# Kernel tuning notes

Measured on AMD Instinct MI355X. Metric: run time of the kernel, lower is better.

Reference implementation:

```python
"""Hybrid decoder layer with two parallel causal token mixers on one RMS-normalised input.
Branch A: dilated sliding-window attention (LongNet-style mixture of dilations (128,1),(512,4),(2048,16)) with a shared T5 relative-position bias.
Branch B: chunkwise-parallel mLSTM matrix memory (xLSTM).
Both branches come from one combined input projection, each has a SiLU gate path, each is projected to D_MODEL,
merged by per-channel sigmoid gates, then one output projection, residual add, final RMSNorm.
Input x: (BATCH, SEQ, D_MODEL) float32. Output: (BATCH, SEQ, D_MODEL).
"""
import math
import jax
import jax.numpy as jnp
from jax import lax

D_MODEL = 1024
BATCH = 8
SEQ = 4096
DEPTH = 1

A_HEADS = 16
A_HEAD_DIM = 64
A_WIDTH = A_HEADS * A_HEAD_DIM
DILATED_PATTERNS = ((128, 1), (512, 4), (2048, 16))
N_BUCKETS = 32
MAX_EXACT = N_BUCKETS // 2
MAX_DISTANCE = 2048
M_HEADS = 4
M_WIDTH = 2 * D_MODEL
M_HEAD_DIM = M_WIDTH // M_HEADS
CONV_K = 4
QKV_BLOCK = 4
CHUNK = 64
EPS = 1e-6
N_IN = 4 * A_WIDTH + 3 * M_WIDTH + 2 * D_MODEL
SPLIT_POINTS = (A_WIDTH, 2 * A_WIDTH, 3 * A_WIDTH, 4 * A_WIDTH, 4 * A_WIDTH + M_WIDTH, 4 * A_WIDTH + 2 * M_WIDTH, 4 * A_WIDTH + 3 * M_WIDTH)


def rmsnorm(x, g):
    xf = x.astype(jnp.float32)
    y = xf * lax.rsqrt(jnp.mean(xf * xf, axis=-1, keepdims=True) + EPS)
    return (y * g.astype(jnp.float32)).astype(x.dtype)


def t5_bucket(dist):
    large = MAX_EXACT + (jnp.log(jnp.maximum(dist, MAX_EXACT).astype(jnp.float32) / MAX_EXACT)
                         / math.log(MAX_DISTANCE / MAX_EXACT) * (N_BUCKETS - MAX_EXACT)).astype(jnp.int32)
    return jnp.where(dist < MAX_EXACT, dist, jnp.minimum(large, N_BUCKETS - 1))


def dilated_band_attention(q, k, v, rel_bias, window, dilation):
    '''Query t attends to t, t-d, t-2d, ..., t-window. Keys are gathered by stride d
    (residue-major reshape), giving a band of window//d steps on each stride-d subsequence.
    Returns per-position output (B,S,H,dh), row max (B,S,H) and softmax denominator (B,S,H).'''
    B, S, H, dh = q.shape
    band = window // dilation
    span = band * dilation
    s_pad = -(-S // span) * span
    L = s_pad // dilation
    nb = L // band

    def to_blocks(t):
        t = jnp.pad(t, ((0, 0), (0, s_pad - S), (0, 0), (0, 0)))
        t = t.reshape(B, L, dilation, H, dh).transpose(0, 2, 3, 1, 4)
        return t.reshape(B, dilation, H, nb, band, dh)

    def with_prev(t):
        prev = jnp.pad(t, ((0, 0), (0, 0), (0, 0), (1, 0), (0, 0), (0, 0)))[:, :, :, :-1]
        return jnp.concatenate([prev, t], axis=4)

    qb = to_blocks(q)
    kc = with_prev(to_blocks(k))
    vc = with_prev(to_blocks(v))
    logits = jnp.einsum('brhnqc,brhnkc->brhnqk', qb, kc, preferred_element_type=jnp.float32) * (dh ** -0.5)
    qi = jnp.arange(band)[:, None]
    kj = jnp.arange(2 * band)[None, :]
    delta = qi + band - kj
    bias = rel_bias.astype(jnp.float32)[t5_bucket(jnp.clip(delta, 0, band) * dilation)]
    bias = jnp.transpose(bias, (2, 0, 1))[:, None]
    key_pos = jnp.arange(nb)[:, None, None] * band + kj[None] - band
    valid = (delta >= 0) & (delta <= band) & (key_pos >= 0)
    logits = jnp.where(valid, logits + bias, -jnp.inf)
    m = jnp.max(logits, axis=-1)
    p = jnp.exp(logits - m[..., None])
    s = jnp.sum(p, axis=-1)
    o = jnp.einsum('brhnqk,brhnkc->brhnqc', p, vc.astype(jnp.float32)) / s[..., None]

    def from_blocks(t):
        t = t.reshape((B, dilation, H, L) + t.shape[5:])
        t = jnp.moveaxis(t, 3, 1)
        return t.reshape((B, s_pad, H) + t.shape[4:])[:, :S]

    return from_blocks(o), from_blocks(m), from_blocks(s)


def dilated_attention(q, k, v, rel_bias):
    B, S, H, dh = q.shape
    outs = [dilated_band_attention(q, k, v, rel_bias, w, d) for (w, d) in DILATED_PATTERNS]
    o = jnp.stack([t[0] for t in outs])
    m = jnp.stack([t[1] for t in outs])
    s = jnp.stack([t[2] for t in outs])
    wgt = jnp.exp(m - jnp.max(m, axis=0, keepdims=True)) * s
    out = jnp.sum(wgt[..., None] * o, axis=0) / jnp.sum(wgt, axis=0)[..., None]
    return out.reshape(B, S, H * dh)


def causal_depthwise_conv(x, w, b):
    S = x.shape[1]
    xp = jnp.pad(x, ((0, 0), (CONV_K - 1, 0), (0, 0)))
    y = b
    for tap in range(CONV_K):
        y = y + xp[:, tap:tap + S] * w[tap]
    return y


def block_diag_proj(x, w):
    B, S, C = x.shape
    return jnp.einsum('bsgi,gio->bsgo', x.reshape(B, S, C // QKV_BLOCK, QKV_BLOCK), w).reshape(B, S, C)


def mlstm_chunkwise(q, k, v, li, lf):
    '''Stabilised mLSTM: C_t = f_t C_{t-1} + i_t v_t k_t^T, n_t = f_t n_{t-1} + i_t k_t,
    h_t = (C_t q_t) / max(|n_t . q_t|, 1), i_t = exp(li_t), f_t = exp(lf_t), running-max stabiliser m.
    q, k, v: (B,S,H,dh); li, lf: (B,S,H). Returns (B,S,H,dh) float32.'''
    B, S, H, dh = q.shape
    nc = S // CHUNK

    def chunks(t):
        t = t.astype(jnp.float32).reshape((B, nc, CHUNK, H) + t.shape[3:])
        return jnp.moveaxis(jnp.moveaxis(t, 1, 0), 3, 2)

    qc, kc, vc = chunks(q), chunks(k) * (dh ** -0.5), chunks(v)
    lic, lfc = chunks(li), chunks(lf)
    tril = jnp.tril(jnp.ones((CHUNK, CHUNK), dtype=bool))

    def step(carry, xs):
        C, n, m = carry
        qt, kt, vt, it, ft = xs
        b = jnp.cumsum(ft, axis=-1)
        g = b[..., -1]
        D = jnp.where(tril, b[..., :, None] - b[..., None, :] + it[..., None, :], -jnp.inf)
        inter = b + m[..., None]
        m_t = jnp.maximum(inter, jnp.max(D, axis=-1))
        qk = jnp.einsum('bhtd,bhsd->bhts', qt, kt) * jnp.exp(D - m_t[..., None])
        w_inter = jnp.exp(inter - m_t)
        num = w_inter[..., None] * jnp.einsum('bhtd,bhde->bhte', qt, C) + jnp.einsum('bhts,bhse->bhte', qk, vt)
        den = w_inter * jnp.einsum('bhtd,bhd->bht', qt, n) + jnp.sum(qk, axis=-1)
        h = num / jnp.maximum(jnp.abs(den), jnp.exp(-m_t))[..., None]
        to_end = g[..., None] - b + it
        m_new = jnp.maximum(g + m, jnp.max(to_end, axis=-1))
        w_s = jnp.exp(to_end - m_new[..., None])
        decay = jnp.exp(g + m - m_new)
        C_new = decay[..., None, None] * C + jnp.einsum('bhsd,bhse->bhde', kt * w_s[..., None], vt)
        n_new = decay[..., None] * n + jnp.einsum('bhs,bhsd->bhd', w_s, kt)
        return (C_new, n_new, m_new), h

    init = (jnp.zeros((B, H, dh, dh), jnp.float32), jnp.zeros((B, H, dh), jnp.float32), jnp.zeros((B, H), jnp.float32))
    _, h = lax.scan(step, init, (qc, kc, vc, lic, lfc))
    return jnp.transpose(h, (1, 0, 3, 2, 4)).reshape(B, S, H, dh)


def mlstm_branch(x_m, z_m, o_m, conv_w, conv_b, wq, wk, wv, w_if, b_if, head_norm_g, skip):
    B, S, _ = x_m.shape
    x_c = jax.nn.silu(causal_depthwise_conv(x_m, conv_w, conv_b))
    q = block_diag_proj(x_c, wq)
    k = block_diag_proj(x_c, wk)
    v = block_diag_proj(x_m, wv)
    gate_pre = (jnp.concatenate([q, k, v], axis=-1) @ w_if + b_if).astype(jnp.float32)
    li = gate_pre[..., :M_HEADS]
    lf = jax.nn.log_sigmoid(gate_pre[..., M_HEADS:])
    heads = lambda t: t.reshape(B, S, M_HEADS, M_HEAD_DIM)
    h = mlstm_chunkwise(heads(q), heads(k), heads(v), li, lf)
    h = jax.nn.sigmoid(heads(o_m).astype(jnp.float32)) * h
    mu = jnp.mean(h, axis=-1, keepdims=True)
    var = jnp.mean(jnp.square(h - mu), axis=-1, keepdims=True)
    h = (h - mu) * lax.rsqrt(var + EPS) * head_norm_g.astype(jnp.float32).reshape(M_HEADS, M_HEAD_DIM)
    h = h.reshape(B, S, M_WIDTH) + skip * x_c
    return h * jax.nn.silu(z_m)


def setup_inputs(seed: int = 0) -> dict:
    key = jax.random.key(seed)
    ks = jax.random.split(key, 20)
    nrm = lambda k, shape, scale: jax.random.normal(k, shape, jnp.float32) * scale
    n_blocks = M_WIDTH // QKV_BLOCK
    x = nrm(ks[0], (BATCH, SEQ, D_MODEL), 1.0)
    norm_in_g = 1.0 + nrm(ks[1], (DEPTH, D_MODEL), 0.02)
    w_in = nrm(ks[2], (DEPTH, D_MODEL, N_IN), D_MODEL ** -0.5)
    gate_b = nrm(ks[3], (DEPTH, 2 * D_MODEL), 0.01)
    conv_w = nrm(ks[4], (DEPTH, CONV_K, M_WIDTH), CONV_K ** -0.5)
    conv_b = nrm(ks[5], (DEPTH, M_WIDTH), 0.01)
    wq_m = nrm(ks[6], (DEPTH, n_blocks, QKV_BLOCK, QKV_BLOCK), QKV_BLOCK ** -0.5)
    wk_m = nrm(ks[7], (DEPTH, n_blocks, QKV_BLOCK, QKV_BLOCK), QKV_BLOCK ** -0.5)
    wv_m = nrm(ks[8], (DEPTH, n_blocks, QKV_BLOCK, QKV_BLOCK), QKV_BLOCK ** -0.5)
    w_if = nrm(ks[9], (DEPTH, 3 * M_WIDTH, 2 * M_HEADS), (3 * M_WIDTH) ** -0.5)
    b_if = jnp.concatenate([nrm(ks[10], (DEPTH, M_HEADS), 0.1),
                            jnp.linspace(3.0, 6.0, M_HEADS)[None] + nrm(ks[11], (DEPTH, M_HEADS), 0.01)], axis=-1)
    head_norm_g = 1.0 + nrm(ks[12], (DEPTH, M_WIDTH), 0.02)
    skip_m = 1.0 + nrm(ks[13], (DEPTH, M_WIDTH), 0.02)
    w_pa = nrm(ks[14], (DEPTH, A_WIDTH, D_MODEL), A_WIDTH ** -0.5)
    w_pb = nrm(ks[15], (DEPTH, M_WIDTH, D_MODEL), M_WIDTH ** -0.5)
    w_out = nrm(ks[16], (DEPTH, D_MODEL, D_MODEL), D_MODEL ** -0.5)
    rel_bias = nrm(ks[17], (N_BUCKETS, A_HEADS), 0.3)
    norm_out_g = 1.0 + nrm(ks[18], (D_MODEL,), 0.02)
    return {'x': x, 'norm_in_g': norm_in_g, 'w_in': w_in, 'gate_b': gate_b, 'conv_w': conv_w, 'conv_b': conv_b,
            'wq_m': wq_m, 'wk_m': wk_m, 'wv_m': wv_m, 'w_if': w_if, 'b_if': b_if, 'head_norm_g': head_norm_g,
            'skip_m': skip_m, 'w_pa': w_pa, 'w_pb': w_pb, 'w_out': w_out, 'rel_bias': rel_bias, 'norm_out_g': norm_out_g}


def reference(x, norm_in_g, w_in, gate_b, conv_w, conv_b, wq_m, wk_m, wv_m, w_if, b_if, head_norm_g,
              skip_m, w_pa, w_pb, w_out, rel_bias, norm_out_g):
    B, S, _ = x.shape
    h = x
    for layer in range(DEPTH):
        xn = rmsnorm(h, norm_in_g[layer])
        proj = xn @ w_in[layer]
        q_a, k_a, v_a, z_a, x_m, z_m, o_m, gates = jnp.split(proj, SPLIT_POINTS, axis=-1)
        to_heads = lambda t: t.reshape(B, S, A_HEADS, A_HEAD_DIM)
        y_a = dilated_attention(to_heads(q_a), to_heads(k_a), to_heads(v_a), rel_bias)
        y_a = (y_a * jax.nn.silu(z_a)) @ w_pa[layer]
        y_m = mlstm_branch(x_m, z_m, o_m, conv_w[layer], conv_b[layer], wq_m[layer], wk_m[layer], wv_m[layer],
                           w_if[layer], b_if[layer], head_norm_g[layer], skip_m[layer]) @ w_pb[layer]
        g = jax.nn.sigmoid(gates.astype(jnp.float32) + gate_b[layer])
        g_a, g_m = jnp.split(g, 2, axis=-1)
        merged = g_a * y_a + g_m * y_m
        h = h + (merged @ w_out[layer]).astype(h.dtype)
    return rmsnorm(h, norm_out_g)
```

## Files before the change

kernel.hip:

```cpp
#define MK_ONE_LAUNCH 1
#include <hip/hip_runtime.h>
#include <hip/hip_cooperative_groups.h>
#include <cstdio>
#include <cstdint>
namespace cg = cooperative_groups;
#define LAS __attribute__((address_space(3)))
#define GAS __attribute__((address_space(1)))
typedef unsigned short bf16;
typedef unsigned v4u __attribute__((ext_vector_type(4)));
typedef unsigned v2u __attribute__((ext_vector_type(2)));
typedef float f32x4 __attribute__((ext_vector_type(4)));
typedef float f32x16 __attribute__((ext_vector_type(16)));
typedef short bf16x8 __attribute__((ext_vector_type(8)));
typedef short s16x4 __attribute__((ext_vector_type(4)));
typedef float f32x2_t __attribute__((ext_vector_type(2)));
typedef __bf16 bf16x2_t __attribute__((ext_vector_type(2)));

constexpr int NWAVES = 8, NTHR = 512;
constexpr int BATCH = 8, SEQ = 4096, DM = 1024, MTOK = BATCH * SEQ;
constexpr int AH = 16, AHD = 64, AW = 1024;
constexpr int MH = 4, MHD = 512, MW = 2048;
constexpr int NIN = 12288;
constexpr int C_QA = 0, C_KA = 1024, C_VA = 2048, C_ZA = 3072, C_XM = 4096, C_ZM = 6144, C_OM = 8192, C_G = 10240;
constexpr int CHUNK = 64, NCHUNK = SEQ / CHUNK;
// ... 18 lines not shown
constexpr size_t WS_R2 = 366 * MiB;
constexpr size_t WS_S = 494 * MiB;
constexpr size_t WS_END = 512 * MiB;
constexpr size_t WS_QA = 238 * MiB, WS_KA = 302 * MiB, WS_VA = 366 * MiB;
constexpr size_t WS_O1 = 430 * MiB;
constexpr size_t WS_A1 = 238 * MiB;
constexpr size_t WS_G = 302 * MiB;
constexpr size_t WS_MRG = 430 * MiB;
constexpr int TAB_WC = 0;
constexpr int TAB_WM = 2048 * 8;
constexpr int TAB_G = 2 * 2048 * 8;
constexpr int TAB_BIAS = TAB_G + 512 * 16;
constexpr int TAB_END = TAB_BIAS + 3 * 16 * 132;

__device__ const unsigned char BUCKET[3][132] = {
 {0,1,2,3,4,5,6,7,8,9,10,11,12,13,14,15,16,16,16,16,16,16,17,17,17,17,17,17,17,17,18,18,18,18,18,18,18,18,18,18,19,19,19,19,19,19,19,19,19,19,19,19,19,19,20,20,20,20,20,20,20,20,20,20,20,20,20,20,20,20,20,20,20,21,21,21,21,21,21,21,21,21,21,21,21,21,21,21,21,21,21,21,21,21,21,21,21,21,21,22,22,22,22,22,22,22,22,22,22,22,22,22,22,22,22,22,22,22,22,22,22,22,22,22,22,22,22,22,22,0,0,0},
 {0,4,8,12,16,16,17,17,18,18,19,19,19,19,20,20,20,20,20,21,21,21,21,21,21,22,22,22,22,22,22,22,22,22,23,23,23,23,23,23,23,23,23,23,23,23,24,24,24,24,24,24,24,24,24,24,24,24,24,24,24,24,25,25,25,25,25,25,25,25,25,25,25,25,25,25,25,25,25,25,25,25,25,26,26,26,26,26,26,26,26,26,26,26,26,26,26,26,26,26,26,26,26,26,26,26,26,26,26,26,26,26,26,27,27,27,27,27,27,27,27,27,27,27,27,27,27,27,27,0,0,0},
 {0,16,18,19,20,21,21,22,22,23,23,23,24,24,24,24,25,25,25,25,25,26,26,26,26,26,26,26,26,27,27,27,27,27,27,27,27,27,27,28,28,28,28,28,28,28,28,28,28,28,28,28,29,29,29,29,29,29,29,29,29,29,29,29,29,29,29,29,29,29,30,30,30,30,30,30,30,30,30,30,30,30,30,30,30,30,30,30,30,30,30,30,30,30,30,31,31,31,31,31,31,31,31,31,31,31,31,31,31,31,31,31,31,31,31,31,31,31,31,31,31,31,31,31,31,31,31,31,31,0,0,0}};

#define DI __device__ __forceinline__
DI unsigned pk2(float lo, float hi) { f32x2_t v = {lo, hi}; bf16x2_t b = __builtin_convertvector(v, bf16x2_t); return __builtin_bit_cast(unsigned, b); }
DI float bflo(unsigned u) { return __uint_as_float(u << 16); }
DI float bfhi(unsigned u) { return __uint_as_float(u & 0xffff0000u); }
DI float sigmoidf_(float x) { return 1.0f / (1.0f + __expf(-x)); }
DI float siluf_(float x) { return x / (1.0f + __expf(-x)); }
DI float wave_sum(float v) {
#pragma unroll
    for (int o = 1; o < 64; o <<= 1) v += __shfl_xor(v, o);
    return v;
}
DI int wg_tid(int wv) { return wv * 64 + (int)__builtin_amdgcn_mbcnt_hi(~0u, __builtin_amdgcn_mbcnt_lo(~0u, 0u)); }
DI int wg_tid_local(int wv) { int z; asm volatile("v_mov_b32 %0, 0" : "=v"(z)); return wv * 64 + (int)__builtin_amdgcn_mbcnt_hi(~0u, __builtin_amdgcn_mbcnt_lo(~0u, (unsigned)z)); }
DI float dot2bf(unsigned a, unsigned b, float acc) { return __builtin_amdgcn_fdot2_f32_bf16(__builtin_bit_cast(bf16x2_t, a), __builtin_bit_cast(bf16x2_t, b), acc, false); }
DI float bperm(float v, int srclane) { return __int_as_float(__builtin_amdgcn_ds_bpermute(srclane << 2, __float_as_int(v))); }
DI int crow(int r, int hi) { return (r & 3) + 8 * (r >> 2) + 4 * hi; }
#define MFMA32(a, b, c) __builtin_amdgcn_mfma_f32_32x32x16_bf16((a), (b), (c), 0, 0, 0)
DI s16x4 tr_read(const LAS unsigned char* p) { return __builtin_bit_cast(s16x4, __builtin_amdgcn_ds_read_tr16_b64_v4i16((LAS s16x4*)p)); }
DI bf16x8 cat8(s16x4 lo, s16x4 hi) { return __builtin_shufflevector(lo, hi, 0, 1, 2, 3, 4, 5, 6, 7); }
DI bf16x8 pack8(float a0, float a1, float a2, float a3, float a4, float a5, float a6, float a7) {
    v4u p; p.x = pk2(a0, a1); p.y = pk2(a2, a3); p.z = pk2(a4, a5); p.w = pk2(a6, a7); return __builtin_bit_cast(bf16x8, p);
}
namespace pg8 {
#define PG8_LAS __attribute__((address_space(3)))
typedef unsigned short bf16_t;
typedef short bf16x8 __attribute__((ext_vector_type(8)));
typedef float f32x4 __attribute__((ext_vector_type(4)));
typedef unsigned u32x4 __attribute__((ext_vector_type(4)));
constexpr int BM = 256, BK = 64, HALF = 128, HTB = HALF * BK * 2  , STAGE_BYTES = 8 * HTB, NXCD = 8, WGM = 8;
// ... 28 lines not shown
        _Pragma("unroll") for (int m = 0; m < 4; ++m) \
        _Pragma("unroll") for (int bj = 0; bj < 2; ++bj) store8(row0 + ai * HALF + m * 16, col0 + bj * HALF, acc[ai][bj][m][0], acc[ai][bj][m][1]); \
    }
DI ::v4u pack_bf16x8(f32x4 v0, f32x4 v1) { ::v4u w; w.x = ::pk2(v0[0], v0[1]); w.y = ::pk2(v0[2], v0[3]); w.z = ::pk2(v1[0], v1[1]); w.w = ::pk2(v1[2], v1[3]); return w; }
DI void unpack_bf16x8(::v4u w, f32x4& v0, f32x4& v1) { v0 = (f32x4){::bflo(w.x), ::bfhi(w.x), ::bflo(w.y), ::bfhi(w.y)}; v1 = (f32x4){::bflo(w.z), ::bfhi(w.z), ::bflo(w.w), ::bfhi(w.w)}; }

struct EpiXM {
    bf16_t* xm; bf16_t* halo;
    DI void store8(int row, int col, f32x4 v0, f32x4 v1) const {
        const ::v4u w = pack_bf16x8(v0, v1);
        *(::v4u*)(xm + (size_t)row * 2048 + col) = w;
        const int r = row & 63;
        if (r >= 61) *(::v4u*)(halo + ((size_t)(row >> 6) * 3 + (r - 61)) * 2048 + col) = w;
    }
    EPI_OPERATOR
};
struct EpiSig {
    bf16_t* out; int ldc; const float* bias;
    DI void store8(int row, int col, f32x4 v0, f32x4 v1) const {
        if (bias) { v0 += *(const f32x4*)(bias + col); v1 += *(const f32x4*)(bias + col + 4); }
#pragma unroll
        for (int i = 0; i < 4; ++i) { v0[i] = ::sigmoidf_(v0[i]); v1[i] = ::sigmoidf_(v1[i]); }
        *(::v4u*)(out + (size_t)row * ldc + col) = pack_bf16x8(v0, v1);
    }
    EPI_OPERATOR
};
struct EpiZM {
    bf16_t* buf;
    DI void store8(int row, int col, f32x4 v0, f32x4 v1) const {
        ::v4u* p = (::v4u*)(buf + (size_t)row * 2048 + col);
        f32x4 h0, h1; unpack_bf16x8(*p, h0, h1);
#pragma unroll
        for (int i = 0; i < 4; ++i) { h0[i] *= ::siluf_(v0[i]); h1[i] *= ::siluf_(v1[i]); }
        *p = pack_bf16x8(h0, h1);
    }
    EPI_OPERATOR
};
struct EpiQKV {
    bf16_t* q; size_t stride;
    DI void store8(int row, int col, f32x4 v0, f32x4 v1) const {
        const int t = col >> 10, c = col & 1023;
        bf16_t* base = q + (size_t)t * stride;
        if (t == 0) { v0 *= ::QSCALE; v1 *= ::QSCALE; }
        *(::v4u*)(base + (size_t)row * 1024 + c) = pack_bf16x8(v0, v1);
    }
    EPI_OPERATOR
};
struct EpiZA {
    const bf16_t* o0; const bf16_t* o1; const bf16_t* o2; const float* st; bf16_t* a1;
    DI void store8(int row, int col, f32x4 v0, f32x4 v1) const {
        const int head = col >> 6;
        const ::f32x2_t s0 = *(const ::f32x2_t*)(st + ((size_t)(0 * ::MTOK + row) * 16 + head) * 2);
        const ::f32x2_t s1 = *(const ::f32x2_t*)(st + ((size_t)(1 * ::MTOK + row) * 16 + head) * 2);
        const ::f32x2_t s2 = *(const ::f32x2_t*)(st + ((size_t)(2 * ::MTOK + row) * 16 + head) * 2);
        const float mx = fmaxf(s0.x, fmaxf(s1.x, s2.x));
        float w0 = __builtin_amdgcn_exp2f(s0.x - mx) * s0.y, w1 = __builtin_amdgcn_exp2f(s1.x - mx) * s1.y, w2 = __builtin_amdgcn_exp2f(s2.x - mx) * s2.y;
        const float inv = 1.0f / (w0 + w1 + w2); w0 *= inv; w1 *= inv; w2 *= inv;
        const size_t off = (size_t)row * 1024 + col;
        f32x4 a0, a1v, b0, b1, c0, c1;
        unpack_bf16x8(*(const ::v4u*)(o0 + off), a0, a1v); unpack_bf16x8(*(const ::v4u*)(o1 + off), b0, b1); unpack_bf16x8(*(const ::v4u*)(o2 + off), c0, c1);
        f32x4 r0 = a0 * w0 + b0 * w1 + c0 * w2, r1 = a1v * w0 + b1 * w1 + c1 * w2;
#pragma unroll
        for (int i = 0; i < 4; ++i) { r0[i] *= ::siluf_(v0[i]); r1[i] *= ::siluf_(v1[i]); }
        *(::v4u*)(a1 + off) = pack_bf16x8(r0, r1);
    }
    EPI_OPERATOR
};
struct EpiYA {
    bf16_t* g;
    DI void store8(int row, int col, f32x4 v0, f32x4 v1) const {
        ::v4u* p = (::v4u*)(g + (size_t)row * 2048 + col);
        f32x4 h0, h1; unpack_bf16x8(*p, h0, h1);
        *p = pack_bf16x8(h0 * v0, h1 * v1);
    }
    EPI_OPERATOR
};
struct EpiYM {
    const bf16_t* g; bf16_t* mrg;
    DI void store8(int row, int col, f32x4 v0, f32x4 v1) const {
        f32x4 t0, t1, g0, g1;
        unpack_bf16x8(*(const ::v4u*)(g + (size_t)row * 2048 + col), t0, t1);
        unpack_bf16x8(*(const ::v4u*)(g + (size_t)row * 2048 + 1024 + col), g0, g1);
        *(::v4u*)(mrg + (size_t)row * 1024 + col) = pack_bf16x8(t0 + g0 * v0, t1 + g1 * v1);
    }
    EPI_OPERATOR
};
struct EpiOut {
    const float* x; float* out;
    DI void store8(int row, int col, f32x4 v0, f32x4 v1) const {
        const size_t off = (size_t)row * 1024 + col;
        *(f32x4*)(out + off) = *(const f32x4*)(x + off) + v0;
        *(f32x4*)(out + off + 4) = *(const f32x4*)(x + off + 4) + v1;
    }
    EPI_OPERATOR
};
}
namespace pg8 {
template <class Epi, class Sched, bool ALIGN_EPI = false, bool SP2 = false>
__device__ __forceinline__ void gemm_phase(PG8_LAS unsigned char* lds, const Gemm g, const Sched& S, const Epi& E, const int tid_in) {
    const int tid = tid_in, wid = __builtin_amdgcn_readfirstlane(tid >> 6), lane = tid & 63, wr = wid >> 2, wc = wid & 3, fr = lane & 15, fq = lane >> 4;
    const int K = g.K, nt = K / BK;
    unsigned voffA[2], voffB[2];
#pragma unroll
    for (int i = 0; i < 2; ++i) { int R, C; stage_rc(tid * 16 + i * 8192, R, C); const int Rb = Epi::PERM ? ((R & ~31) + perm32(R & 31)) : R;
        voffA[i] = (unsigned)(R * K + C) * 2u; voffB[i] = (unsigned)(Rb * K + C) * 2u; }
    const size_t kstep = (size_t)(BK * 2);
    const size_t hstep = (size_t)HALF * K * 2;
    const size_t tstep = 2 * hstep;
    const unsigned ldsw = (unsigned)wid * 1024u;
    const int aoff = lds_byte(wr * 64 + fr, fq * 8), boff = lds_byte(wc * 32 + fr, fq * 8);
#define PG8_SA(b, h) (((b) * 2 + (h)) * HTB)
#define PG8_SB(b, h) ((4 + (b) * 2 + (h)) * HTB)
#define PG8_STAGE(bufoff, gbase, voff) do { _Pragma("unroll") for (int _i = 0; _i < 2; ++_i) \
        __builtin_amdgcn_global_load_lds((const unsigned*)((const char*)(gbase) + (voff)[_i]), (PG8_LAS unsigned*)(lds + (bufoff) + ldsw + _i * 8192), 16, 0, 0); } while (0)
#define PG8_LDA(dst, b, h) do { _Pragma("unroll") for (int m = 0; m < 4; ++m) _Pragma("unroll") for (int k = 0; k < 2; ++k) dst[m][k] = *(const PG8_LAS bf16x8*)(lds + PG8_SA(b, h) + aoff + m * 2048 + k * 1024); } while (0)
// ... 181 lines not shown
            }
        }
        mx = fmaxf(mx, bperm(mx, lane ^ 32));
        float lsum = 0.f;
#pragma unroll
        for (int kt = 0; kt < 5; ++kt)
#pragma unroll
            for (int rr = 0; rr < 16; ++rr) { const float e = __builtin_amdgcn_exp2f(st[kt][rr] - mx); st[kt][rr] = e; lsum += e; }
        lsum += bperm(lsum, lane ^ 32);
        f32x16 o[2]; o[0] = (f32x16){}; o[1] = (f32x16){};
#pragma unroll
        for (int kt = 0; kt < 5; ++kt)
#pragma unroll
            for (int s2 = 0; s2 < 2; ++s2) {
                const bf16x8 pb = pack8(st[kt][8 * s2 + 0], st[kt][8 * s2 + 1], st[kt][8 * s2 + 2], st[kt][8 * s2 + 3], st[kt][8 * s2 + 4], st[kt][8 * s2 + 5], st[kt][8 * s2 + 6], st[kt][8 * s2 + 7]);
                const int jrow = 32 * w + 32 * kt + 16 * s2 + 4 * hi + q4;
#pragma unroll
                for (int dt = 0; dt < 2; ++dt) {
                    const LAS unsigned char* a0 = lds + V_OFF + jrow * KP + (32 * dt + 16 * gidx + 4 * p4) * 2;
                    const bf16x8 va = cat8(tr_read(a0), tr_read(a0 + 8 * KP));
                    o[dt] = MFMA32(va, pb, o[dt]);
                }
            }
        const float inv = 1.0f / lsum;
        bf16* orow = (d.p == 0 ? T.Oa : T.Ob + (size_t)(d.p - 1) * MTOK * AW) + qrow * 1024 + d.h * 64;
#pragma unroll
        for (int dt = 0; dt < 2; ++dt)
#pragma unroll
            for (int g4 = 0; g4 < 4; ++g4) {
                v2u wv_; wv_.x = pk2(o[dt][4 * g4] * inv, o[dt][4 * g4 + 1] * inv); wv_.y = pk2(o[dt][4 * g4 + 2] * inv, o[dt][4 * g4 + 3] * inv);
                *(v2u*)(orow + 32 * dt + 8 * g4 + 4 * hi) = wv_;
            }
        if (hi == 0) { f32x2_t sv = {mx, lsum}; *(f32x2_t*)(T.st + ((size_t)d.p * MTOK + qrow) * 32 + d.h * 2) = sv; }
        __syncthreads();
    }
}
}
namespace mpre {
constexpr int TP = 144;
constexpr int XC_OFF = 0, XM_OFF = 256 * TP, QT_OFF = 2 * 256 * TP, W_OFF = 3 * 256 * TP;
constexpr int RED_OFF = 0, GRED_OFF = 4 * 4096;
constexpr int WCV_OFF = W_OFF, WCB_OFF = WCV_OFF + 8192, WG_OFF = WCB_OFF + 2048, WGC_OFF = WG_OFF + 8192, WGM_OFF = WGC_OFF + 8192, LDS_BYTES = WGM_OFF + 8192;
struct Tensors { const bf16* xm; const bf16* halo; bf16* kimg; bf16* vimg; bf16* qimg; float* gp; bf16* S; const float* convw; const float* convb; const bf16* WcT; const bf16* WmT; const float* G; };

DI void phase(LAS unsigned char* lds, const Tensors& T, int G, int blk, int wv) {
    const int tid_ = wg_tid_local(wv);
    const int tid = tid_, lane = tid & 63, l31 = lane & 31, hi = lane >> 5, w = __builtin_amdgcn_readfirstlane(tid >> 6);
// ... 368 lines not shown
            __builtin_amdgcn_sched_barrier(0);
        }
#pragma unroll
        for (int id = 0; id < 2; ++id) {
            float v = nacc[id]; v += bperm(v, lane ^ 32);
            if (hi == 0) { const float nv = decay * nsw[32 * id + l31] + v; nsw[32 * id + l31] = nv; nsb[32 * id + l31] = (unsigned short)(pk2(nv, 0.f) & 0xffffu); }
        }
        STAGE_VW(vnxt);
        vown = vnext;
        if (VAR != 4) __syncthreads();
#pragma unroll
        for (int tt = 0; tt < 2; ++tt) {
            float nm[4] = {0.f, 0.f, 0.f, 0.f};
#pragma unroll
            for (int src = 0; src < 8; ++src) {
                const v2u pv = *(const LAS v2u*)(pbuf + ((((src * 2 + iew) * 2 + tt) * 4 + ksw) * 512) + lane * 8);
                nm[0] += bflo(pv.x); nm[1] += bfhi(pv.x); nm[2] += bflo(pv.y); nm[3] += bfhi(pv.y);
            }
            const int t = 32 * tt + l31;
            float den = 0.f;
#pragma unroll
            for (int src = 0; src < 8; ++src) den += denp[src * 64 + t];
            const float dn = fmaxf(fabsf(den), tt ? thr1 : thr0);
            const float inv = 1.0f / dn;
            v2u wv; wv.x = pk2(nm[0] * inv, nm[1] * inv); wv.y = pk2(nm[2] * inv, nm[3] * inv);
            if (VAR == 0 || (VAR != 0 && wv.x == 0x12345678u && wv.y == 0x9abcdef0u)) *(v2u*)(hg + (size_t)(64 * c + t) * 2048 + 32 * iew + 8 * ksw + 4 * hi) = wv;
        }
        Mc = Mc2;
    }
    __syncthreads();
}
#undef MFMAV
#undef STAGE_VW
template <int VAR> DI void phase(LAS unsigned char* lds, const Tensors& T, int G, int blk, int wv) {
#pragma unroll 1
    for (int u = blk; u < 256; u += G) {
        const int xcd = u & 7, j = u >> 3;
        unit<VAR>(lds, T, xcd * 4 + (j >> 3), j & 7, wv);
    }
}
}
namespace mpost {
constexpr int GSTR = 576;
constexpr int XC_OFF = 0, WV_OFF = 128 * GSTR, PRM_OFF = WV_OFF + 128 * 64, LDS_BYTES = PRM_OFF + 4096;
struct Tensors { bf16* hm; const bf16* om; const bf16* kimg; const float* wv; const float* hng; const float* skip; };

DI void phase(LAS unsigned char* lds, const Tensors& T, int G, int blk, int wv) {
    const int tid_ = wg_tid_local(wv);
    int tid = tid_, t5 = tid >> 4, seg = tid & 15;
    const int NU = BATCH * NCHUNK * MH;
    if (blk >= NU) return;
    const int nitems = 2 * ((NU - blk + G - 1) / G);
    unsigned voff = (unsigned)(t5 * 4096 + seg * 8);
    v2u hxv[8], ogv[8], res[8]; v4u sr[8];
    auto rowbase = [&](int it) -> size_t { const int u_ = blk + (it >> 1) * G; return ((size_t)(u_ >> 8) * SEQ + 64 * ((u_ >> 2) & 63) + 32 * (it & 1)) * 2048 + 512 * (u_ & 3); };
    auto fetch_ho = [&](int it) {
        const size_t rb = rowbase(it);
        const char* hb = (const char*)(T.hm + rb); const char* ob = (const char*)(T.om + rb);
#pragma unroll
        for (int k = 0; k < 8; ++k) { hxv[k] = *(const v2u*)(hb + voff + k * 128); ogv[k] = *(const v2u*)(ob + voff + k * 128); }
    };
    auto fetch_stage = [&](int un) {
        const int u_ = blk + un * G, h_ = u_ & 3, c_ = (u_ >> 2) & 63, b_ = u_ >> 8;
        const char* base = (const char*)T.kimg + (size_t)((b_ * 4 + h_) * 64 + c_) * 65536;
        const int tq = tid;
#pragma unroll
        for (int k = 0; k < 2; ++k) {
            const int id = tq + 512 * k, pb = id & 7, g = id >> 3, ks = pb >> 1, hi_ = pb & 1;
// ... 19 lines not shown
            }
#pragma unroll
            for (int k = 0; k < 2; ++k) {
                const int id = tid + 512 * k, pb = id & 7, g = id >> 3, ks = pb >> 1, hi_ = pb & 1;
                const unsigned a0[4] = {sr[4 * k].x, sr[4 * k].y, sr[4 * k].z, sr[4 * k].w}, a1[4] = {sr[4 * k + 1].x, sr[4 * k + 1].y, sr[4 * k + 1].z, sr[4 * k + 1].w};
                const unsigned a2[4] = {sr[4 * k + 2].x, sr[4 * k + 2].y, sr[4 * k + 2].z, sr[4 * k + 2].w}, a3[4] = {sr[4 * k + 3].x, sr[4 * k + 3].y, sr[4 * k + 3].z, sr[4 * k + 3].w};
#pragma unroll
                for (int m = 0; m < 4; ++m) {
                    const int tok = 16 * ks + 8 * (m >> 1) + 4 * hi_ + 2 * (m & 1);
                    v2u e0, e1;
                    e0.x = (a0[m] & 0xffffu) | (a1[m] << 16); e0.y = (a2[m] & 0xffffu) | (a3[m] << 16);
                    e1.x = (a0[m] >> 16) | (a1[m] & 0xffff0000u); e1.y = (a2[m] >> 16) | (a3[m] & 0xffff0000u);
                    *(LAS v2u*)(lds + XC_OFF + g * GSTR + tok * 8) = e0;
                    *(LAS v2u*)(lds + XC_OFF + g * GSTR + (tok + 1) * 8) = e1;
                }
            }
            __syncthreads();
        }
        float uv[32]; float sum = 0.f;
#pragma unroll
        for (int k = 0; k < 8; ++k) {
            const int gi = seg + 16 * k;
            const float hv[4] = {bflo(hxv[k].x), bfhi(hxv[k].x), bflo(hxv[k].y), bfhi(hxv[k].y)};
            const float ov[4] = {bflo(ogv[k].x), bfhi(ogv[k].x), bflo(ogv[k].y), bfhi(ogv[k].y)};
            const LAS f32x4* wp = (const LAS f32x4*)(lds + WV_OFF + gi * 64);
            const f32x4 w0 = wp[0], w1 = wp[1], w2 = wp[2], w3 = wp[3];
#pragma unroll
            for (int o = 0; o < 4; ++o) {
                const float v = hv[0] * w0[o] + hv[1] * w1[o] + hv[2] * w2[o] + hv[3] * w3[o];
                const float x = v * ov[o];
                uv[4 * k + o] = x; sum += x;
            }
            __builtin_amdgcn_sched_barrier(0);
        }
        if (it > 0) {
            char* pb_ = (char*)(T.hm + rowbase(it - 1));
#pragma unroll
            for (int k = 0; k < 8; ++k) *(v2u*)(pb_ + voff + k * 128) = res[k];
        }
        fetch_ho(it + 1 < nitems ? it + 1 : it);
        if (pass == 1) fetch_stage((it >> 1) + 1 < (nitems >> 1) ? (it >> 1) + 1 : (it >> 1));
        sum += bperm(sum, tid ^ 1); sum += bperm(sum, tid ^ 2); sum += bperm(sum, tid ^ 4); sum += bperm(sum, tid ^ 8);
        const float mean = sum * (1.0f / 512.0f);
        float sq = 0.f;
#pragma unroll
        for (int i = 0; i < 32; ++i) { const float d = uv[i] - mean; sq += d * d; }
        sq += bperm(sq, tid ^ 1); sq += bperm(sq, tid ^ 2); sq += bperm(sq, tid ^ 4); sq += bperm(sq, tid ^ 8);
        const float rstd = 1.0f / sqrtf(sq * (1.0f / 512.0f) + EPS);
#pragma unroll
        for (int k = 0; k < 8; ++k) {
            const int gi = seg + 16 * k;
            const f32x4 gn = *(const LAS f32x4*)(lds + PRM_OFF + gi * 16), sk = *(const LAS f32x4*)(lds + PRM_OFF + 2048 + gi * 16);
            const v2u xc = *(const LAS v2u*)(lds + XC_OFF + gi * GSTR + t * 8);
            const float xv[4] = {bflo(xc.x), bfhi(xc.x), bflo(xc.y), bfhi(xc.y)};
            float r[4];
#pragma unroll
            for (int o = 0; o < 4; ++o) r[o] = (uv[4 * k + o] - mean) * rstd * gn[o] + sk[o] * xv[o];
            res[k].x = pk2(r[0], r[1]); res[k].y = pk2(r[2], r[3]);
            if (k & 1) __builtin_amdgcn_sched_barrier(0);
        }
#pragma unroll
        for (int k = 0; k < 8; ++k) asm volatile("" : "+v"(hxv[k].x), "+v"(hxv[k].y), "+v"(ogv[k].x), "+v"(ogv[k].y));
        if (pass == 1) {
#pragma unroll
            for (int k = 0; k < 8; ++k) asm volatile("" : "+v"(sr[k].x), "+v"(sr[k].y), "+v"(sr[k].z), "+v"(sr[k].w));
            __syncthreads();
        }
    }
    {
        char* pb_ = (char*)(T.hm + rowbase(nitems - 1));
#pragma unroll
        for (int k = 0; k < 8; ++k) *(v2u*)(pb_ + voff + k * 128) = res[k];
    }
}
}

DI void transpose_item(const float* W, int K, int N, bf16* WT, const float* kscale, LAS float* scr, int item, int lane) {
    const int nblk = N / 32, kb = item / nblk, nb = item % nblk, k0 = 64 * kb, n0 = 32 * nb;
#pragma unroll 8
    for (int i = 0; i < 32; ++i) { const int kk = 2 * i + (lane >> 5); float v = W[(size_t)(k0 + kk) * N + n0 + (lane & 31)]; if (kscale) v *= kscale[k0 + kk]; scr[kk * 33 + (lane & 31)] = v; }
    asm volatile("s_waitcnt lgkmcnt(0)" ::: "memory");
    const int cc = lane & 7;
#pragma unroll
    for (int j = 0; j < 4; ++j) { const int n = (lane >> 3) + 8 * j; const LAS float* s = scr + (8 * cc) * 33 + n;
        v4u o; o.x = pk2(s[0 * 33], s[1 * 33]); o.y = pk2(s[2 * 33], s[3 * 33]); o.z = pk2(s[4 * 33], s[5 * 33]); o.w = pk2(s[6 * 33], s[7 * 33]);
        *(v4u*)(WT + (size_t)(n0 + n) * K + k0 + 8 * cc) = o; }
    asm volatile("s_waitcnt lgkmcnt(0)" ::: "memory");
}
DI void rms_row_to_bf16(const float* xrow, bf16* orow, int lane) {
    const f32x4* xr = (const f32x4*)xrow + lane;
    f32x4 v[4]; float s = 0.f;
#pragma unroll
    for (int j = 0; j < 4; ++j) { v[j] = xr[64 * j]; s += (v[j][0] * v[j][0] + v[j][1] * v[j][1]) + (v[j][2] * v[j][2] + v[j][3] * v[j][3]); }
    const float r = 1.0f / sqrtf(wave_sum(s) * (1.0f / 1024.0f) + EPS);
    v2u* o8 = (v2u*)orow + lane;
#pragma unroll
    for (int j = 0; j < 4; ++j) { v2u w; w.x = pk2(v[j][0] * r, v[j][1] * r); w.y = pk2(v[j][2] * r, v[j][3] * r); o8[64 * j] = w; }
}
DI void rms_row_inplace(float* row, const float* g, int lane) {
    f32x4* xr = (f32x4*)row + lane; const f32x4* gr = (const f32x4*)g + lane;
    f32x4 v[4]; float s = 0.f;
#pragma unroll
    for (int j = 0; j < 4; ++j) { v[j] = xr[64 * j]; s += (v[j][0] * v[j][0] + v[j][1] * v[j][1]) + (v[j][2] * v[j][2] + v[j][3] * v[j][3]); }
    const float r = 1.0f / sqrtf(wave_sum(s) * (1.0f / 1024.0f) + EPS);
#pragma unroll
    for (int j = 0; j < 4; ++j) xr[64 * j] = v[j] * r * gr[64 * j];
}
constexpr int N_PHASES = 15;
constexpr int LDS_TOTAL = 163840, XB_LDS_OFF = 163840 - 16;
static_assert(pg8::STAGE_BYTES <= XB_LDS_OFF && att::LDS_BYTES <= XB_LDS_OFF && mpre::LDS_BYTES <= XB_LDS_OFF && mscan::LDS_BYTES <= XB_LDS_OFF && mpost::LDS_BYTES <= XB_LDS_OFF, "LDS map vs barrier words");
static_assert(pg8::STAGE_BYTES <= LDS_TOTAL && att::LDS_BYTES <= LDS_TOTAL && mpre::LDS_BYTES <= LDS_TOTAL && mscan::LDS_BYTES <= LDS_TOTAL && mpost::LDS_BYTES <= LDS_TOTAL, "LDS map");

struct Args { const float* in[18]; float* out; unsigned char* ws; int ph_lo, ph_hi; };

DI void prologue(const Args& a, LAS unsigned char* lds, int G, int blk, int wvi) {
    const int tid = wg_tid_local(wvi), lane = tid & 63, wave = __builtin_amdgcn_readfirstlane(tid >> 6);
    unsigned char* ws = a.ws;
    LAS float* scr = (LAS float*)(lds + wave * 16384);
    const int gw = blk * NWAVES + wave, NGW = G * NWAVES;
    constexpr int I_IN = (DM / 64) * (NIN / 32), I_PA = (AW / 64) * (DM / 32), I_PB = (MW / 64) * (DM / 32), I_OUT = (DM / 64) * (DM / 32);
    constexpr int NITEMS = I_IN + I_PA + I_PB + I_OUT;
    for (int it = gw; it < NITEMS; it += NGW) {
        int r = it;
        if (r < I_IN) { transpose_item(a.in[2], DM, NIN, (bf16*)(ws + WS_WIN), a.in[1], scr, r, lane); continue; } r -= I_IN;
        if (r < I_PA) { transpose_item(a.in[13], AW, DM, (bf16*)(ws + WS_WPA), nullptr, scr, r, lane); continue; } r -= I_PA;
        if (r < I_PB) { transpose_item(a.in[14], MW, DM, (bf16*)(ws + WS_WPB), nullptr, scr, r, lane); continue; } r -= I_PB;
        transpose_item(a.in[15], DM, DM, (bf16*)(ws + WS_WOUT), nullptr, scr, r, lane);
// ... 108 lines not shown
    __builtin_amdgcn_fence(__ATOMIC_ACQUIRE, "workgroup");
}

__global__ void __launch_bounds__(NTHR) mk_fwd(Args a) {
    extern __shared__ __attribute__((aligned(16))) unsigned char lds_raw[];
    LAS unsigned char* lds = (LAS unsigned char*)lds_raw;
    const int G = gridDim.x, blk = blockIdx.x;
    const int wv = __builtin_amdgcn_readfirstlane(threadIdx.x >> 6);
    volatile LAS unsigned* bst = (volatile LAS unsigned*)(lds + XB_LDS_OFF);
    if (wg_tid_local(wv) < 4) bst[wg_tid_local(wv)] = 0u;
    __syncthreads();
    (void)xcd_barrier_post((unsigned*)(a.ws + WS_CTL) + 1024, bst, wg_tid_local(wv));
#define XBAR() do { XcdBarrier xb_; xb_.bar = (unsigned*)(a.ws + WS_CTL) + 1024; xb_.x = xb_xcc_id(); xb_.st = (volatile LAS unsigned*)(lds + XB_LDS_OFF); xcd_barrier(xb_, wg_tid_local(wv)); } while (0)
    unsigned char* ws = a.ws;
    const int lo = a.ph_lo, hi = a.ph_hi;
    bf16* XN = (bf16*)(ws + WS_XN); bf16* WIN = (bf16*)(ws + WS_WIN);
#ifndef PH_MASK
#define PH_MASK 0x7fff
#endif
#define IN(k) (((PH_MASK >> (k)) & 1) && lo <= (k) && (k) < hi)
#ifndef REP_MASK
#define REP_MASK 0
#endif
#define REPEAT(k, body) do { body; if ((REP_MASK >> (k)) & 1) { XBAR(); body; } } while (0)
#define SEAM(k) do { if (IN(k) && IN((k) + 1)) { if (lo < 0) grid_sync_(wg_tid_local(wv)); XBAR(); } } while (0)
#define GEMM_PHASE(EPI, E, Aop, Bop, NN, KK) do { pg8::Gemm g{(const pg8::bf16_t*)(Aop), (const pg8::bf16_t*)(Bop), MTOK, (NN), (KK)}; pg8::StaticOrder S; S.init(MTOK, (NN), G, blk); \
        pg8::gemm_phase<EPI, pg8::StaticOrder, true, true>(lds, g, S, E, wg_tid_local(wv)); } while (0)

    if (IN(0)) { REPEAT(0, prologue(a, lds, G, blk, wv)); } SEAM(0);
    if (IN(1)) {
        pg8::EpiXM E{(bf16*)(ws + WS_R0), (bf16*)(ws + WS_HALO)};
        REPEAT(1, GEMM_PHASE(pg8::EpiXM, E, XN, WIN + (size_t)C_XM * DM, MW, DM));
    } SEAM(1);
    if (IN(2)) {
        const float* tab = (const float*)(ws + WS_TAB);
        mpre::Tensors T{(const bf16*)(ws + WS_R0), (const bf16*)(ws + WS_HALO), (bf16*)(ws + WS_R1), (bf16*)a.out, (bf16*)(ws + WS_R2), (float*)(ws + WS_GP), (bf16*)(ws + WS_S), a.in[4], a.in[5], (const bf16*)(tab + TAB_WC), (const bf16*)(tab + TAB_WM), tab + TAB_G};
        REPEAT(2, mpre::phase(lds, T, G, blk, wv));
    } SEAM(2);
    if (IN(3)) {
        mscan::Tensors T{(const bf16*)(ws + WS_R2), (const bf16*)(ws + WS_R1), (const bf16*)a.out, (const bf16*)(ws + WS_S), (const float*)(ws + WS_GP), a.in[10], (float*)(ws + WS_SCAL), (bf16*)(ws + WS_R0)};
        mscan::phase<0>(lds, T, G, blk, wv);
#ifdef SCAN_PROBE
        XBAR(); mscan::phase<SCAN_PROBE>(lds, T, G, blk, wv);
#endif
    } SEAM(3);
    if (IN(4)) {
        pg8::EpiSig E{(bf16*)(ws + WS_R2), MW, nullptr};
        REPEAT(4, GEMM_PHASE(pg8::EpiSig, E, XN, WIN + (size_t)C_OM * DM, MW, DM));
    } SEAM(4);
    if (IN(5)) {
        mpost::Tensors T{(bf16*)(ws + WS_R0), (const bf16*)(ws + WS_R2), (const bf16*)(ws + WS_R1), a.in[8], a.in[11], a.in[12]};
        mpost::phase(lds, T, G, blk, wv);
    } SEAM(5);
    if (IN(6)) {
        pg8::EpiZM E{(bf16*)(ws + WS_R0)};
        GEMM_PHASE(pg8::EpiZM, E, XN, WIN + (size_t)C_ZM * DM, MW, DM);
    }
    if (IN(7)) {
        pg8::EpiQKV E{(bf16*)(ws + WS_QA), (size_t)(WS_KA - WS_QA) / 2};
        REPEAT(7, GEMM_PHASE(pg8::EpiQKV, E, XN, WIN + (size_t)C_QA * DM, 3 * AW, DM));
    } SEAM(7);
    if (IN(8)) {
        att::Tensors T{(const bf16*)(ws + WS_QA), (const bf16*)(ws + WS_KA), (const bf16*)(ws + WS_VA), (bf16*)(ws + WS_O1), (bf16*)a.out, (float*)(ws + WS_ST), (const float*)(ws + WS_TAB) + TAB_BIAS};
        REPEAT(8, att::phase(lds, T, G, blk, wv));
    } SEAM(8);
    if (IN(9)) {
        pg8::EpiZA E{(const bf16*)(ws + WS_O1), (const bf16*)a.out, (const bf16*)a.out + (size_t)MTOK * AW, (const float*)(ws + WS_ST), (bf16*)(ws + WS_A1)};
        REPEAT(9, GEMM_PHASE(pg8::EpiZA, E, XN, WIN + (size_t)C_ZA * DM, AW, DM));
    }
    if (IN(10)) {
        pg8::EpiSig E{(bf16*)(ws + WS_G), 2 * DM, a.in[3]};
        REPEAT(10, GEMM_PHASE(pg8::EpiSig, E, XN, WIN + (size_t)C_G * DM, 2 * DM, DM));
    } SEAM(10);
    if (IN(11)) {
        pg8::EpiYA E{(bf16*)(ws + WS_G)};
        GEMM_PHASE(pg8::EpiYA, E, ws + WS_A1, ws + WS_WPA, DM, AW);
    }
    if (IN(11) && IN(12)) {
        asm volatile("s_waitcnt vmcnt(0)" ::: "memory"); __syncthreads();
        if (wg_tid_local(wv) == 0) { __builtin_amdgcn_fence(__ATOMIC_ACQUIRE, "agent"); asm volatile("s_waitcnt vmcnt(0)" ::: "memory"); }
        __syncthreads();
    }
    if (IN(12)) {
        pg8::EpiYM E{(const bf16*)(ws + WS_G), (bf16*)(ws + WS_MRG)};
        REPEAT(12, GEMM_PHASE(pg8::EpiYM, E, ws + WS_R0, ws + WS_WPB, DM, MW));
    } SEAM(12);
    if (IN(13)) {
        pg8::EpiOut E{a.in[0], a.out};
        REPEAT(13, GEMM_PHASE(pg8::EpiOut, E, ws + WS_MRG, ws + WS_WOUT, DM, DM));
    } SEAM(13);
#ifdef EXTRA_SYNCS
    if (IN(13) && IN(14)) { for (int i = 0; i < EXTRA_SYNCS; ++i) XBAR(); }
#endif
    if (IN(14)) {
        const int lane = wg_tid_local(wv) & 63, wave = wv;
        for (int m = blk * NWAVES + wave; m < MTOK; m += G * NWAVES) rms_row_inplace(a.out + (size_t)m * DM, a.in[17], lane);
    }
#undef IN
#undef SEAM
#undef GEMM_PHASE
}

#ifndef MK_ONE_LAUNCH
#define MK_ONE_LAUNCH 0
#endif
extern "C" void kernel_launch(void* const* d_in, const int* in_sizes, int n_in, void* d_out, int out_size, void* d_ws, size_t ws_size, hipStream_t stream) {
    static int grid = 0;
    if (grid == 0) {
        if (n_in != 18 || in_sizes[0] != MTOK * DM || out_size != MTOK * DM || ws_size < WS_END) { fprintf(stderr, "kernel_launch: unexpected shapes (n_in %d, ws %zu)\n", n_in, ws_size); grid = -1; return; }
        int dev = 0, cus = 0, per_cu = 0;
        (void)hipGetDevice(&dev); (void)hipDeviceGetAttribute(&cus, hipDeviceAttributeMultiprocessorCount, dev);
        if (hipFuncSetAttribute((const void*)mk_fwd, hipFuncAttributeMaxDynamicSharedMemorySize, LDS_TOTAL) != hipSuccess) { fprintf(stderr, "kernel_launch: hipFuncSetAttribute failed\n"); grid = -1; return; }
        if (hipOccupancyMaxActiveBlocksPerMultiprocessor(&per_cu, (const void*)mk_fwd, NTHR, LDS_TOTAL) != hipSuccess || per_cu < 1) { fprintf(stderr, "kernel_launch: occupancy query says %d\n", per_cu); per_cu = 1; }
        (void)hipGetLastError();
        grid = cus * (per_cu > 1 ? 1 : per_cu);
    }
    if (grid < 0) return;
    if (hipMemsetAsync((char*)d_ws + WS_CTL, 0, 65536, stream) != hipSuccess) { fprintf(stderr, "kernel_launch: hipMemsetAsync failed\n"); return; }
    Args a{};
    for (int i = 0; i < 18; ++i) a.in[i] = (const float*)d_in[i];
// ... 14 lines not shown
```

Before: 2.186 ms.

## Merge z_m and o_m projections into one GEMM and fuse gating into mLSTM post

Phase 4 now runs the z_m and o_m projections as one 4096-wide GEMM that writes raw bf16 into two buffers, one of them the output buffer used as scratch. The separate phase 6 GEMM with its read-modify-write SiLU epilogue is removed. The sigmoid of o_m and the SiLU(z_m) multiply move into the mLSTM post-processing pass, which saves a GEMM launch region and a full reread and rewrite of the 2048-wide branch output. Divisions, sqrt reciprocals and expf are also replaced with hardware rcp, rsq and exp2 intrinsics. Debug probe epilogues are added behind macros.

```diff
diff --git a/kernel.hip b/kernel.hip
--- a/kernel.hip
+++ b/kernel.hip
@@ -64,8 +64,9 @@
 DI unsigned pk2(float lo, float hi) { f32x2_t v = {lo, hi}; bf16x2_t b = __builtin_convertvector(v, bf16x2_t); return __builtin_bit_cast(unsigned, b); }
 DI float bflo(unsigned u) { return __uint_as_float(u << 16); }
 DI float bfhi(unsigned u) { return __uint_as_float(u & 0xffff0000u); }
-DI float sigmoidf_(float x) { return 1.0f / (1.0f + __expf(-x)); }
-DI float siluf_(float x) { return x / (1.0f + __expf(-x)); }
+DI float rcpf_(float x) { return __builtin_amdgcn_rcpf(x); }
+DI float sigmoidf_(float x) { return rcpf_(1.0f + __builtin_amdgcn_exp2f(-LOG2E * x)); }
+DI float siluf_(float x) { return x * rcpf_(1.0f + __builtin_amdgcn_exp2f(-LOG2E * x)); }
 DI float wave_sum(float v) {
 #pragma unroll
     for (int o = 1; o < 64; o <<= 1) v += __shfl_xor(v, o);
@@ -140,6 +141,14 @@
 #pragma unroll
         for (int i = 0; i < 4; ++i) { v0[i] = ::sigmoidf_(v0[i]); v1[i] = ::sigmoidf_(v1[i]); }
         *(::v4u*)(out + (size_t)row * ldc + col) = pack_bf16x8(v0, v1);
+    }
+    EPI_OPERATOR
+};
+struct EpiRaw2 {
+    bf16_t* o0; bf16_t* o1;
+    DI void store8(int row, int col, f32x4 v0, f32x4 v1) const {
+        bf16_t* base = (col >> 11) ? o1 : o0;
+        *(::v4u*)(base + (size_t)row * 2048 + (col & 2047)) = pack_bf16x8(v0, v1);
     }
     EPI_OPERATOR
 };
@@ -173,7 +182,7 @@
         const ::f32x2_t s2 = *(const ::f32x2_t*)(st + ((size_t)(2 * ::MTOK + row) * 16 + head) * 2);
         const float mx = fmaxf(s0.x, fmaxf(s1.x, s2.x));
         float w0 = __builtin_amdgcn_exp2f(s0.x - mx) * s0.y, w1 = __builtin_amdgcn_exp2f(s1.x - mx) * s1.y, w2 = __builtin_amdgcn_exp2f(s2.x - mx) * s2.y;
-        const float inv = 1.0f / (w0 + w1 + w2); w0 *= inv; w1 *= inv; w2 *= inv;
+        const float inv = ::rcpf_(w0 + w1 + w2); w0 *= inv; w1 *= inv; w2 *= inv;
         const size_t off = (size_t)row * 1024 + col;
         f32x4 a0, a1v, b0, b1, c0, c1;
         unpack_bf16x8(*(const ::v4u*)(o0 + off), a0, a1v); unpack_bf16x8(*(const ::v4u*)(o1 + off), b0, b1); unpack_bf16x8(*(const ::v4u*)(o2 + off), c0, c1);
@@ -209,6 +218,20 @@
         const size_t off = (size_t)row * 1024 + col;
         *(f32x4*)(out + off) = *(const f32x4*)(x + off) + v0;
         *(f32x4*)(out + off + 4) = *(const f32x4*)(x + off + 4) + v1;
+    }
+    EPI_OPERATOR
+};
+struct EpiNull {
+    float* sink;
+    DI void store8(int row, int col, f32x4 v0, f32x4 v1) const { if (v0[0] == 1.234567e-30f && v1[3] == 7.654321e-31f) sink[(size_t)row * 1024 + (col & 1023)] = v0[1] + v1[2] + v0[2] + v0[3] + v1[0] + v1[1]; }
+    EPI_OPERATOR
+};
+struct EpiProbe {
+    bf16_t* out; int ldc; int rowmask;
+    DI void store8(int row, int col, f32x4 v0, f32x4 v1) const {
+#pragma unroll
+        for (int i = 0; i < 4; ++i) { v0[i] = ::sigmoidf_(v0[i]); v1[i] = ::sigmoidf_(v1[i]); }
+        *(::v4u*)(out + (size_t)(row & rowmask) * ldc + col) = pack_bf16x8(v0, v1);
     }
     EPI_OPERATOR
 };
@@ -436,7 +459,7 @@
                     o[dt] = MFMA32(va, pb, o[dt]);
                 }
             }
-        const float inv = 1.0f / lsum;
+        const float inv = rcpf_(lsum);
         bf16* orow = (d.p == 0 ? T.Oa : T.Ob + (size_t)(d.p - 1) * MTOK * AW) + qrow * 1024 + d.h * 64;
 #pragma unroll
         for (int dt = 0; dt < 2; ++dt)
@@ -851,7 +874,7 @@
 #pragma unroll
             for (int src = 0; src < 8; ++src) den += denp[src * 64 + t];
             const float dn = fmaxf(fabsf(den), tt ? thr1 : thr0);
-            const float inv = 1.0f / dn;
+            const float inv = rcpf_(dn);
             v2u wv; wv.x = pk2(nm[0] * inv, nm[1] * inv); wv.y = pk2(nm[2] * inv, nm[3] * inv);
             if (VAR == 0 || (VAR != 0 && wv.x == 0x12345678u && wv.y == 0x9abcdef0u)) *(v2u*)(hg + (size_t)(64 * c + t) * 2048 + 32 * iew + 8 * ksw + 4 * hi) = wv;
         }
@@ -872,7 +895,7 @@
 namespace mpost {
 constexpr int GSTR = 576;
 constexpr int XC_OFF = 0, WV_OFF = 128 * GSTR, PRM_OFF = WV_OFF + 128 * 64, LDS_BYTES = PRM_OFF + 4096;
-struct Tensors { bf16* hm; const bf16* om; const bf16* kimg; const float* wv; const float* hng; const float* skip; };
+struct Tensors { bf16* hm; const bf16* om; const bf16* zm; const bf16* kimg; const float* wv; const float* hng; const float* skip; };
 
 DI void phase(LAS unsigned char* lds, const Tensors& T, int G, int blk, int wv) {
     const int tid_ = wg_tid_local(wv);
@@ -938,7 +961,7 @@
         for (int k = 0; k < 8; ++k) {
             const int gi = seg + 16 * k;
             const float hv[4] = {bflo(hxv[k].x), bfhi(hxv[k].x), bflo(hxv[k].y), bfhi(hxv[k].y)};
-            const float ov[4] = {bflo(ogv[k].x), bfhi(ogv[k].x), bflo(ogv[k].y), bfhi(ogv[k].y)};
+            const float ov[4] = {sigmoidf_(bflo(ogv[k].x)), sigmoidf_(bfhi(ogv[k].x)), sigmoidf_(bflo(ogv[k].y)), sigmoidf_(bfhi(ogv[k].y))};
             const LAS f32x4* wp = (const LAS f32x4*)(lds + WV_OFF + gi * 64);
             const f32x4 w0 = wp[0], w1 = wp[1], w2 = wp[2], w3 = wp[3];
 #pragma unroll
@@ -954,6 +977,10 @@
 #pragma unroll
             for (int k = 0; k < 8; ++k) *(v2u*)(pb_ + voff + k * 128) = res[k];
         }
+        v2u zc[8];
+        { const char* zb = (const char*)(T.zm + rowbase(it));
+#pragma unroll
+          for (int k = 0; k < 8; ++k) zc[k] = *(const v2u*)(zb + voff + k * 128); }
         fetch_ho(it + 1 < nitems ? it + 1 : it);
         if (pass == 1) fetch_stage((it >> 1) + 1 < (nitems >> 1) ? (it >> 1) + 1 : (it >> 1));
         sum += bperm(sum, tid ^ 1); sum += bperm(sum, tid ^ 2); sum += bperm(sum, tid ^ 4); sum += bperm(sum, tid ^ 8);
@@ -962,7 +989,7 @@
 #pragma unroll
         for (int i = 0; i < 32; ++i) { const float d = uv[i] - mean; sq += d * d; }
         sq += bperm(sq, tid ^ 1); sq += bperm(sq, tid ^ 2); sq += bperm(sq, tid ^ 4); sq += bperm(sq, tid ^ 8);
-        const float rstd = 1.0f / sqrtf(sq * (1.0f / 512.0f) + EPS);
+        const float rstd = __builtin_amdgcn_rsqf(sq * (1.0f / 512.0f) + EPS);
 #pragma unroll
         for (int k = 0; k < 8; ++k) {
             const int gi = seg + 16 * k;
@@ -970,8 +997,9 @@
             const v2u xc = *(const LAS v2u*)(lds + XC_OFF + gi * GSTR + t * 8);
             const float xv[4] = {bflo(xc.x), bfhi(xc.x), bflo(xc.y), bfhi(xc.y)};
             float r[4];
-#pragma unroll
-            for (int o = 0; o < 4; ++o) r[o] = (uv[4 * k + o] - mean) * rstd * gn[o] + sk[o] * xv[o];
+            const float zv[4] = {bflo(zc[k].x), bfhi(zc[k].x), bflo(zc[k].y), bfhi(zc[k].y)};
+#pragma unroll
+            for (int o = 0; o < 4; ++o) r[o] = ((uv[4 * k + o] - mean) * rstd * gn[o] + sk[o] * xv[o]) * siluf_(zv[o]);
             res[k].x = pk2(r[0], r[1]); res[k].y = pk2(r[2], r[3]);
             if (k & 1) __builtin_amdgcn_sched_barrier(0);
         }
@@ -1008,7 +1036,7 @@
     f32x4 v[4]; float s = 0.f;
 #pragma unroll
     for (int j = 0; j < 4; ++j) { v[j] = xr[64 * j]; s += (v[j][0] * v[j][0] + v[j][1] * v[j][1]) + (v[j][2] * v[j][2] + v[j][3] * v[j][3]); }
-    const float r = 1.0f / sqrtf(wave_sum(s) * (1.0f / 1024.0f) + EPS);
+    const float r = __builtin_amdgcn_rsqf(wave_sum(s) * (1.0f / 1024.0f) + EPS);
     v2u* o8 = (v2u*)orow + lane;
 #pragma unroll
     for (int j = 0; j < 4; ++j) { v2u w; w.x = pk2(v[j][0] * r, v[j][1] * r); w.y = pk2(v[j][2] * r, v[j][3] * r); o8[64 * j] = w; }
@@ -1018,7 +1046,7 @@
     f32x4 v[4]; float s = 0.f;
 #pragma unroll
     for (int j = 0; j < 4; ++j) { v[j] = xr[64 * j]; s += (v[j][0] * v[j][0] + v[j][1] * v[j][1]) + (v[j][2] * v[j][2] + v[j][3] * v[j][3]); }
-    const float r = 1.0f / sqrtf(wave_sum(s) * (1.0f / 1024.0f) + EPS);
+    const float r = __builtin_amdgcn_rsqf(wave_sum(s) * (1.0f / 1024.0f) + EPS);
 #pragma unroll
     for (int j = 0; j < 4; ++j) xr[64 * j] = v[j] * r * gr[64 * j];
 }
@@ -1173,7 +1201,11 @@
 #ifndef REP_MASK
 #define REP_MASK 0
 #endif
+#ifdef NULL_EPI_PROBE
+#define REPEAT(k, body) do { body; if ((REP_MASK >> (k)) & 1) { XBAR(); { pg8::EpiNull En{a.out}; pg8::Gemm g2{(const pg8::bf16_t*)XN, (const pg8::bf16_t*)WIN, MTOK, NULL_EPI_PROBE, DM}; pg8::StaticOrder S2; S2.init(MTOK, NULL_EPI_PROBE, G, blk); pg8::gemm_phase<pg8::EpiNull, pg8::StaticOrder, true, true>(lds, g2, S2, En, wg_tid_local(wv)); } } } while (0)
+#else
 #define REPEAT(k, body) do { body; if ((REP_MASK >> (k)) & 1) { XBAR(); body; } } while (0)
+#endif
 #define SEAM(k) do { if (IN(k) && IN((k) + 1)) { if (lo < 0) grid_sync_(wg_tid_local(wv)); XBAR(); } } while (0)
 #define GEMM_PHASE(EPI, E, Aop, Bop, NN, KK) do { pg8::Gemm g{(const pg8::bf16_t*)(Aop), (const pg8::bf16_t*)(Bop), MTOK, (NN), (KK)}; pg8::StaticOrder S; S.init(MTOK, (NN), G, blk); \
         pg8::gemm_phase<EPI, pg8::StaticOrder, true, true>(lds, g, S, E, wg_tid_local(wv)); } while (0)
@@ -1196,17 +1228,13 @@
 #endif
     } SEAM(3);
     if (IN(4)) {
-        pg8::EpiSig E{(bf16*)(ws + WS_R2), MW, nullptr};
-        REPEAT(4, GEMM_PHASE(pg8::EpiSig, E, XN, WIN + (size_t)C_OM * DM, MW, DM));
+        pg8::EpiRaw2 E{(bf16*)a.out, (bf16*)(ws + WS_R2)};
+        REPEAT(4, GEMM_PHASE(pg8::EpiRaw2, E, XN, WIN + (size_t)C_ZM * DM, 2 * MW, DM));
     } SEAM(4);
     if (IN(5)) {
-        mpost::Tensors T{(bf16*)(ws + WS_R0), (const bf16*)(ws + WS_R2), (const bf16*)(ws + WS_R1), a.in[8], a.in[11], a.in[12]};
+        mpost::Tensors T{(bf16*)(ws + WS_R0), (const bf16*)(ws + WS_R2), (const bf16*)a.out, (const bf16*)(ws + WS_R1), a.in[8], a.in[11], a.in[12]};
         mpost::phase(lds, T, G, blk, wv);
     } SEAM(5);
-    if (IN(6)) {
-        pg8::EpiZM E{(bf16*)(ws + WS_R0)};
-        GEMM_PHASE(pg8::EpiZM, E, XN, WIN + (size_t)C_ZM * DM, MW, DM);
-    }
     if (IN(7)) {
         pg8::EpiQKV E{(bf16*)(ws + WS_QA), (size_t)(WS_KA - WS_QA) / 2};
         REPEAT(7, GEMM_PHASE(pg8::EpiQKV, E, XN, WIN + (size_t)C_QA * DM, 3 * AW, DM));
@@ -1247,6 +1275,22 @@
         const int lane = wg_tid_local(wv) & 63, wave = wv;
         for (int m = blk * NWAVES + wave; m < MTOK; m += G * NWAVES) rms_row_inplace(a.out + (size_t)m * DM, a.in[17], lane);
     }
+#ifdef END_PROBE
+    if (IN(14)) {
+        XBAR();
+        pg8::Gemm g2{(const pg8::bf16_t*)XN, (const pg8::bf16_t*)WIN, MTOK, 6144, DM}; pg8::StaticOrder S2; S2.init(MTOK, 6144, G, blk);
+#if END_PROBE == 1
+        pg8::EpiNull En{(float*)(ws + WS_R0)};
+        pg8::gemm_phase<pg8::EpiNull, pg8::StaticOrder, true, true>(lds, g2, S2, En, wg_tid_local(wv));
+#elif END_PROBE == 2
+        pg8::EpiProbe En{(pg8::bf16_t*)(ws + WS_R0), 6144, 0x7fffffff};
+        pg8::gemm_phase<pg8::EpiProbe, pg8::StaticOrder, true, true>(lds, g2, S2, En, wg_tid_local(wv));
+#else
+        pg8::EpiProbe En{(pg8::bf16_t*)(ws + WS_R0), 6144, 255};
+        pg8::gemm_phase<pg8::EpiProbe, pg8::StaticOrder, true, true>(lds, g2, S2, En, wg_tid_local(wv));
+#endif
+    }
+#endif
 #undef IN
 #undef SEAM
 #undef GEMM_PHASE
```

Result: faster. 2.116 ms (-3.2%).
